# Optimization experiments

Hardware: AMD Instinct MI355X
Metric: run time of the kernel (lower is better)

## Reference

```python
import math
import jax
import jax.numpy as jnp
from jax import lax

D_MODEL = 2048
BATCH = 4
SEQ = 2048
DEPTH = 4

A_W = D_MODEL // 2
A_GROUPS = 8
A_GW = A_W // A_GROUPS
CHUNK = 128
B_W = D_MODEL // 2
HY_ORDER = 2
HY_EMB = 33
HY_FW = 64
HY_MIN_DECAY = -math.log(1e-2) / 1.5
HY_MAX_DECAY = -math.log(1e-2) / 0.3
C_N = 64
C_W = D_MODEL // 2
C_H = C_W // C_N
W_LORA = 48
A_LORA = 48
V_LORA = 32
G_LORA = 128
N_DIR = 2
N_BRANCH = 3
C_IN = 3 * C_W + G_LORA + N_DIR * W_LORA + N_DIR * A_LORA
N_IN = 2 * A_W + 3 * B_W + C_IN + N_BRANCH * D_MODEL
D_FF = -(-8 * D_MODEL // (3 * 256)) * 256
RMS_EPS = 1e-6
LN_EPS = 1e-5
GN_EPS = 64e-5


def rms_norm(x, g):
    xf = x.astype(jnp.float32)
    y = xf * lax.rsqrt(jnp.mean(xf * xf, axis=-1, keepdims=True) + RMS_EPS)
    return (y * g.astype(jnp.float32)).astype(x.dtype)


def norm_last(x, eps):
    xf = x.astype(jnp.float32)
    mu = jnp.mean(xf, axis=-1, keepdims=True)
    var = jnp.mean(jnp.square(xf - mu), axis=-1, keepdims=True)
    return (xf - mu) * lax.rsqrt(var + eps)


def shift_prev(z):
    return jnp.pad(z[:, :-1], ((0, 0), (1, 0), (0, 0)))


def shift_next(z):
    return jnp.pad(z[:, 1:], ((0, 0), (0, 1), (0, 0)))


def spatial_gating(u_raw, v_raw, ln_g, ln_b, ws, bs):
    bsz, seq, _ = u_raw.shape
    u = jax.nn.gelu(u_raw, approximate=False)
    v = jax.nn.gelu(v_raw, approximate=False)
    v = (norm_last(v, LN_EPS) * ln_g.astype(jnp.float32) + ln_b.astype(jnp.float32)).astype(u.dtype)
    vc = v.reshape(bsz, seq // CHUNK, CHUNK, A_GROUPS, A_GW)
    s = jnp.einsum('gpq,bcqgd->bcpgd', ws, vc) + bs.T[:, :, None]
    return u * s.reshape(bsz, seq, A_W)


def hyena_filter_spectrum(seq, w1, b1, w2, b2, w3, b3, w4, freq, log_decay):
    w1, b1, w2, b2, w3, b3, w4, freq, log_decay = (
        p.astype(jnp.float32) for p in (w1, b1, w2, b2, w3, b3, w4, freq, log_decay))
    t = jnp.linspace(0.0, 1.0, seq, dtype=jnp.float32)[:, None]
    bands = (HY_EMB - 1) // 2
    fr = jnp.linspace(1e-4, bands - 1, bands, dtype=jnp.float32)
    ang = (2.0 * math.pi / seq) * jnp.arange(seq, dtype=jnp.float32)[:, None] * fr[None, :]
    feats = jnp.concatenate([t, jnp.cos(ang), -jnp.sin(ang)], axis=-1)
    z = jnp.sin(freq * (feats @ w1 + b1))
    z = jnp.sin(freq * (z @ w2 + b2))
    z = jnp.sin(freq * (z @ w3 + b3))
    h = (z @ w4).reshape(seq, N_DIR, HY_ORDER, B_W)
    h = h * jnp.exp(-t[:, :, None, None] * jnp.exp(log_decay)[None])
    h = h / jnp.sum(jnp.abs(h), axis=(0, 1), keepdims=True)
    taps = jnp.concatenate(
        [h[:, 0], jnp.zeros((1, HY_ORDER, B_W), jnp.float32), h[:0:-1, 1]], axis=0)
    return jnp.fft.rfft(taps, axis=0)


def long_conv(z, spec, skip):
    seq = z.shape[1]
    zf = jnp.fft.rfft(z.astype(jnp.float32), n=2 * seq, axis=1)
    y = jnp.fft.irfft(zf * spec[None], n=2 * seq, axis=1)[:, :seq]
    return (y + skip.astype(jnp.float32) * z.astype(jnp.float32)).astype(z.dtype)


def hyena_mixer(cols, conv_w, conv_b, w1, b1, w2, b2, w3, b3, w4, freq, log_decay, bias_d):
    zc = conv_w[0] * shift_prev(cols) + conv_w[1] * cols + conv_w[2] * shift_next(cols) + conv_b
    x1, x2, v = jnp.split(zc, 3, axis=-1)
    spec = hyena_filter_spectrum(cols.shape[1], w1, b1, w2, b2, w3, b3, w4, freq, log_decay)
    z = x1 * long_conv(v, spec[:, 0], bias_d[0])
    return x2 * long_conv(z, spec[:, 1], bias_d[1])


def to_scan(z_fwd, z_bwd):
    return jnp.stack([z_fwd, z_bwd[:, ::-1]], axis=0).transpose(2, 0, 1, 3, 4).astype(jnp.float32)


def wkv7_scan(r, w, k, v, a, b):
    s0 = jnp.zeros(r.shape[1:] + (C_N,), jnp.float32)

    def step(s, inp):
        r_t, w_t, k_t, v_t, a_t, b_t = inp
        sa = jnp.einsum('dbhij,dbhj->dbhi', s, a_t)
        s = s * w_t[..., None, :] + sa[..., :, None] * b_t[..., None, :] + v_t[..., :, None] * k_t[..., None, :]
        return s, jnp.einsum('dbhij,dbhj->dbhi', s, r_t)

    _, y = lax.scan(step, s0, (r, w, k, v, a, b))
    return y


def rwkv7_mixer(cols, v_first, v_mix, mu_prev, mu_next, w0, w2, a0, a2, g2, k_k, k_a, r_k, ln_g, ln_b):
    bsz, seq, _ = cols.shape
    c = cols + mu_prev * (shift_prev(cols) - cols) + mu_next * (shift_next(cols) - cols)
    r, k, v, gd, wd, ad = jnp.split(
        c, [C_W, 2 * C_W, 3 * C_W, 3 * C_W + G_LORA, 3 * C_W + G_LORA + N_DIR * W_LORA], axis=-1)
    wd = wd.reshape(bsz, seq, N_DIR, W_LORA)
    ad = ad.reshape(bsz, seq, N_DIR, A_LORA)
    w_log = -jax.nn.softplus(-(w0 + jnp.einsum('btdr,drc->btdc', jnp.tanh(wd), w2))) - 0.5
    decay = jnp.exp(-jnp.exp(w_log))
    a = jax.nn.sigmoid(a0 + jnp.einsum('btdr,drc->btdc', ad, a2))
    if v_mix is None:
        v_first = v
    else:
        v0, v1, v2 = v_mix
        v = v + (v_first - v) * jax.nn.sigmoid(v0 + (v @ v1) @ v2)
    g = jax.nn.sigmoid(gd) @ g2
    heads = (bsz, seq, C_H, C_N)
    dheads = (bsz, seq, N_DIR, C_H, C_N)
    kk = (k * k_k).reshape(heads).astype(jnp.float32)
    kk = kk / jnp.maximum(jnp.sqrt(jnp.sum(kk * kk, axis=-1, keepdims=True)), 1e-12)
    k_d = (k[:, :, None] * (1.0 + (a - 1.0) * k_a)).reshape(dheads)
    a_h = a.reshape(dheads)
    decay_h = decay.reshape(dheads)
    r_h = r.reshape(heads)
    v_h = v.reshape(heads)
    y = wkv7_scan(
        to_scan(r_h, r_h),
        to_scan(decay_h[:, :, 0], decay_h[:, :, 1]),
        to_scan(k_d[:, :, 0], k_d[:, :, 1]),
        to_scan(v_h, v_h),
        to_scan(-kk, -kk),
        to_scan(kk * a_h[:, :, 0], kk * a_h[:, :, 1]))
    y = (y[:, 0] + y[::-1, 1]).transpose(1, 0, 2, 3)
    y = norm_last(y, GN_EPS).reshape(bsz, seq, C_W) * ln_g.astype(jnp.float32) + ln_b.astype(jnp.float32)
    bonus = jnp.sum(r_h[:, :, None] * k_d * r_k, axis=(2, 4))[..., None] * v_h
    out = (y + bonus.reshape(bsz, seq, C_W).astype(jnp.float32)) * g.astype(jnp.float32)
    return out.astype(cols.dtype), v_first


def setup_inputs(seed: int = 0) -> dict:
    key = jax.random.key(seed)
    keys = iter(jax.random.split(key, 64))
    L = DEPTH

    def nrm(shape, scale):
        return scale * jax.random.normal(next(keys), shape, jnp.float32)

    def unif(shape, lo, hi):
        return jax.random.uniform(next(keys), shape, jnp.float32, lo, hi)

    return {
        'x': nrm((BATCH, SEQ, D_MODEL), 1.0),
        'norm_mix_g': 1.0 + nrm((L, D_MODEL), 0.02),
        'w_in': nrm((L, D_MODEL, N_IN), D_MODEL ** -0.5),
        'gm_ln_g': 1.0 + nrm((L, A_W), 0.02),
        'gm_ln_b': nrm((L, A_W), 0.02),
        'gm_ws': nrm((L, A_GROUPS, CHUNK, CHUNK), CHUNK ** -0.5),
        'gm_bs': 1.0 + nrm((L, A_GROUPS, CHUNK), 0.1),
        'hy_conv_w': nrm((L, 3, 3 * B_W), 0.5),
        'hy_conv_b': nrm((L, 3 * B_W), 0.02),
        'hy_w1': nrm((L, HY_EMB, HY_FW), HY_EMB ** -0.5),
        'hy_b1': nrm((L, HY_FW), 0.02),
        'hy_w2': nrm((L, HY_FW, HY_FW), HY_FW ** -0.5),
        'hy_b2': nrm((L, HY_FW), 0.02),
        'hy_w3': nrm((L, HY_FW, HY_FW), HY_FW ** -0.5),
        'hy_b3': nrm((L, HY_FW), 0.02),
        'hy_w4': nrm((L, HY_FW, N_DIR * HY_ORDER * B_W), HY_FW ** -0.5),
        'hy_freq': 1.0 + nrm((L, HY_FW), 0.1),
        'hy_log_decay': unif((L, N_DIR, HY_ORDER, B_W), math.log(HY_MIN_DECAY), math.log(HY_MAX_DECAY)),
        'hy_bias_d': nrm((L, HY_ORDER, B_W), 0.5),
        'rw_mu_prev': unif((L, C_IN), 0.0, 0.5),
        'rw_mu_next': unif((L, C_IN), 0.0, 0.5),
        'rw_w0': unif((L, N_DIR, C_W), -6.0, -1.0),
        'rw_w2': nrm((L, N_DIR, W_LORA, C_W), 0.5 * W_LORA ** -0.5),
        'rw_a0': nrm((L, N_DIR, C_W), 0.1),
        'rw_a2': nrm((L, N_DIR, A_LORA, C_W), A_LORA ** -0.5),
        'rw_v0': 1.0 + nrm((L - 1, C_W), 0.1),
        'rw_v1': nrm((L - 1, C_W, V_LORA), C_W ** -0.5),
        'rw_v2': nrm((L - 1, V_LORA, C_W), V_LORA ** -0.5),
        'rw_g2': nrm((L, G_LORA, C_W), G_LORA ** -0.5),
        'rw_k_k': 0.85 + nrm((L, C_W), 0.02),
        'rw_k_a': 1.0 + nrm((L, C_W), 0.02),
        'rw_r_k': nrm((L, C_H, C_N), 0.1),
        'rw_ln_g': 1.0 + nrm((L, C_W), 0.02),
        'rw_ln_b': nrm((L, C_W), 0.02),
        'w_branch_a': nrm((L, A_W, D_MODEL), A_W ** -0.5),
        'w_branch_b': nrm((L, B_W, D_MODEL), B_W ** -0.5),
        'w_branch_c': nrm((L, C_W, D_MODEL), C_W ** -0.5),
        'w_out': nrm((L, D_MODEL, D_MODEL), D_MODEL ** -0.5),
        'norm_ffn_g': 1.0 + nrm((L, D_MODEL), 0.02),
        'w_ffn_gate': nrm((L, D_MODEL, D_FF), D_MODEL ** -0.5),
        'w_ffn_up': nrm((L, D_MODEL, D_FF), D_MODEL ** -0.5),
        'w_ffn_down': nrm((L, D_FF, D_MODEL), D_FF ** -0.5),
        'norm_final_g': 1.0 + nrm((D_MODEL,), 0.02),
    }


def reference(x, norm_mix_g, w_in, gm_ln_g, gm_ln_b, gm_ws, gm_bs, hy_conv_w, hy_conv_b,
              hy_w1, hy_b1, hy_w2, hy_b2, hy_w3, hy_b3, hy_w4, hy_freq, hy_log_decay, hy_bias_d,
              rw_mu_prev, rw_mu_next, rw_w0, rw_w2, rw_a0, rw_a2, rw_v0, rw_v1, rw_v2, rw_g2,
              rw_k_k, rw_k_a, rw_r_k, rw_ln_g, rw_ln_b, w_branch_a, w_branch_b, w_branch_c, w_out,
              norm_ffn_g, w_ffn_gate, w_ffn_up, w_ffn_down, norm_final_g):
    bsz, seq, _ = x.shape
    v_first = None
    for l in range(DEPTH):
        h = rms_norm(x, norm_mix_g[l])
        proj = h @ w_in[l]
        a_cols, b_cols, c_cols, gate_cols = jnp.split(
            proj, [2 * A_W, 2 * A_W + 3 * B_W, 2 * A_W + 3 * B_W + C_IN], axis=-1)
        u, v = jnp.split(a_cols, 2, axis=-1)
        y_a = spatial_gating(u, v, gm_ln_g[l], gm_ln_b[l], gm_ws[l], gm_bs[l])
        y_b = hyena_mixer(b_cols, hy_conv_w[l], hy_conv_b[l], hy_w1[l], hy_b1[l], hy_w2[l], hy_b2[l],
                          hy_w3[l], hy_b3[l], hy_w4[l], hy_freq[l], hy_log_decay[l], hy_bias_d[l])
        v_mix = None if l == 0 else (rw_v0[l - 1], rw_v1[l - 1], rw_v2[l - 1])
        y_c, v_first = rwkv7_mixer(c_cols, v_first, v_mix, rw_mu_prev[l], rw_mu_next[l], rw_w0[l], rw_w2[l],
                                   rw_a0[l], rw_a2[l], rw_g2[l], rw_k_k[l], rw_k_a[l], rw_r_k[l],
                                   rw_ln_g[l], rw_ln_b[l])
        gates = jax.nn.sigmoid(gate_cols).reshape(bsz, seq, N_BRANCH, D_MODEL)
        merged = (gates[:, :, 0] * (y_a @ w_branch_a[l])
                  + gates[:, :, 1] * (y_b @ w_branch_b[l])
                  + gates[:, :, 2] * (y_c @ w_branch_c[l]))
        x = x + merged @ w_out[l]
        h = rms_norm(x, norm_ffn_g[l])
        x = x + (jax.nn.silu(h @ w_ffn_gate[l]) * (h @ w_ffn_up[l])) @ w_ffn_down[l]
    return rms_norm(x, norm_final_g)
```

## Files before the change

kernel.hip:

```cpp
#include <hip/hip_runtime.h>
#include <cstdio>
#include <cstdint>

#ifndef PROBE_DUP
#define PROBE_DUP -1
#endif
#ifndef MK_LAUNCH_PER_PHASE
#define MK_LAUNCH_PER_PHASE 0
#endif

#define GAS __attribute__((address_space(1)))
#define LAS __attribute__((address_space(3)))
typedef unsigned short bf16_t;
typedef short bf16x8 __attribute__((ext_vector_type(8)));
typedef float f32x4 __attribute__((ext_vector_type(4)));
typedef float f32x2 __attribute__((ext_vector_type(2)));
typedef unsigned u32x4 __attribute__((ext_vector_type(4)));
typedef unsigned u32x2 __attribute__((ext_vector_type(2)));

constexpr int NB = 4, T = 2048, M = NB * T, D = 2048, DEPTH = 4;
constexpr int AW = 1024, AG = 8, CHUNK = 128;
constexpr int BW = 1024;
constexpr int CW = 1024, CH = 16, CN = 64, WL = 48, AL = 48, VL = 32, GL = 128;
constexpr int CIN = 3 * CW + GL + 2 * WL + 2 * AL;
constexpr int CINP = 3584;
constexpr int NIN = 2 * AW + 3 * BW + CIN + 3 * D;
constexpr int DFF = 5632;
constexpr int HYF = 64, HYE = 33;
// ... 27 lines not shown
constexpr size_t WS_PG = WS_PC + (size_t)M * CINP * 2;
constexpr size_t WS_PB = WS_PG + (size_t)M * 6144 * 2;
constexpr size_t WS_STATS = WS_PB + (size_t)3072 * M * 2;
constexpr size_t WS_R = WS_STATS + 1 * MiB;
constexpr size_t ACT1K = (size_t)M * 1024 * 4;
constexpr size_t WS_V = WS_R + ACT1K;
constexpr size_t WS_AA = WS_V + ACT1K;
constexpr size_t WS_WD = WS_AA + ACT1K;
constexpr size_t WS_KD = WS_WD + 2 * ACT1K;
constexpr size_t WS_BD = WS_KD + 2 * ACT1K;
constexpr size_t WS_GG = WS_BD + 2 * ACT1K;
constexpr size_t WS_VFIRST = WS_GG + ACT1K;
constexpr size_t WS_YS = WS_VFIRST + ACT1K;
constexpr size_t WS_YA = WS_YS + 2 * ACT1K;
constexpr size_t WS_YB = WS_YA + (size_t)M * 1024 * 2;
constexpr size_t WS_YC = WS_YB + (size_t)M * 1024 * 2;
constexpr size_t WS_PBR = WS_YC + (size_t)M * 1024 * 2;
constexpr size_t WS_MERGED = WS_PBR + (size_t)3 * M * D * 2;
constexpr size_t WS_ACT = WS_MERGED + (size_t)M * D * 2;
constexpr size_t WS_WLORA = WS_ACT + (size_t)M * DFF * 2;
constexpr int LORA_K = 416;
constexpr size_t WLORA_L = (size_t)1024 * LORA_K * 2;
constexpr size_t WS_V1T = WS_WLORA + 4 * WLORA_L;
constexpr size_t WS_END = WS_V1T + 3 * (size_t)32 * 1024 * 2;

constexpr int CW_BAR = 4096;

constexpr int LDS_BYTES = 147456;
constexpr int LDS_MISC_OFF = 145408;
constexpr int NTHREADS = 512, NWAVES = 8;

__device__ __forceinline__ unsigned f2bf(float f) { unsigned u = __builtin_bit_cast(unsigned, f); return (u + 0x7fffu + ((u >> 16) & 1u)) >> 16; }
__device__ __forceinline__ unsigned pk2(float lo, float hi) { return f2bf(lo) | (f2bf(hi) << 16); }
__device__ __forceinline__ float bf2f(unsigned h) { return __builtin_bit_cast(float, h << 16); }
__device__ __forceinline__ float bflo(unsigned w) { return __builtin_bit_cast(float, w << 16); }
__device__ __forceinline__ float bfhi(unsigned w) { return __builtin_bit_cast(float, w & 0xffff0000u); }
__device__ __forceinline__ float wave_sum(float v) {
#pragma unroll
    for (int o = 1; o < 64; o <<= 1) v += __shfl_xor(v, o);
    return v;
}
__device__ __forceinline__ int opaque_tid() { int t = threadIdx.x; asm volatile("" : "+v"(t)); return t; }
template <int CTRL> __device__ __forceinline__ float dpp_mov(float v) { return __builtin_bit_cast(float, __builtin_amdgcn_update_dpp(0, __builtin_bit_cast(int, v), CTRL, 0xf, 0xf, true)); }
__device__ __forceinline__ float sigmoidf_(float x) { return 1.f / (1.f + __expf(-x)); }
__device__ __forceinline__ float gelu_exact(float x) { return 0.5f * x * (1.f + erff(x * 0.70710678118654752f)); }

#define XB_TMO      128
// ... 252 lines not shown
#undef PG8_STAGE
#undef PG8_LDA
#undef PG8_LDB
#undef PG8_MMA
#undef PG8_WAIT_V
#undef PG8_WAIT_L
#undef PG8_BAR
#undef PG8_SCHED
}
}

struct Args { const float* in[N_INPUTS]; float* out; unsigned char* ws; int ph_lo, ph_hi; };
constexpr int PTAB_OFF = LDS_MISC_OFF + 256;
struct PT {
    LAS unsigned char* lds;
    __device__ __forceinline__ unsigned long long raw(int i) const { const u32x2 v = *(const LAS u32x2*)(lds + PTAB_OFF + 8 * i);
        return ((unsigned long long)(unsigned)__builtin_amdgcn_readfirstlane((int)v.y) << 32) | (unsigned long long)(unsigned)__builtin_amdgcn_readfirstlane((int)v.x); }
    __device__ __forceinline__ const float* in(int i) const { return (const float*)raw(i); }
    __device__ __forceinline__ float* out() const { return (float*)raw(N_INPUTS); }
    __device__ __forceinline__ unsigned char* ws() const { return (unsigned char*)raw(N_INPUTS + 1); }
};

__device__ __forceinline__ void transpose_item(const float* W, int Nsrc, int k0, int n0, bf16_t* WT, int Kd, int drow0, LAS float* scr, int lane) {
#pragma unroll 8
    for (int i = 0; i < 32; ++i) { const int kk = 2 * i + (lane >> 5); scr[kk * 33 + (lane & 31)] = W[(size_t)(k0 + kk) * Nsrc + n0 + (lane & 31)]; }
    asm volatile("s_waitcnt lgkmcnt(0)" ::: "memory");
    const int c = lane & 7;
#pragma unroll
    for (int j = 0; j < 4; ++j) { const int n = (lane >> 3) + 8 * j; const LAS float* s = scr + (8 * c) * 33 + n;
        u32x4 o; o.x = pk2(s[0 * 33], s[1 * 33]); o.y = pk2(s[2 * 33], s[3 * 33]); o.z = pk2(s[4 * 33], s[5 * 33]); o.w = pk2(s[6 * 33], s[7 * 33]);
        *(u32x4*)(WT + (size_t)(drow0 + n) * Kd + k0 + 8 * c) = o; }
    asm volatile("s_waitcnt lgkmcnt(0)" ::: "memory");
}

constexpr int IT_WIN = 32 * 458, IT_BR = 16 * 64, IT_OUT = 32 * 64, IT_GU = 32 * 176, IT_DN = 88 * 64;
constexpr int IT_LAYER = IT_WIN + 3 * IT_BR + IT_OUT + 2 * IT_GU + IT_DN;

__device__ __forceinline__ void prologue_a(const PT& a, LAS unsigned char* lds) {
    unsigned char* ws = a.ws();
    const int tid = opaque_tid(), lane = tid & 63, wave = tid >> 6;
    const int gw = blockIdx.x * NWAVES + wave, NGW = gridDim.x * NWAVES;
    const size_t gt = (size_t)blockIdx.x * NTHREADS + tid, NGT = (size_t)gridDim.x * NTHREADS;
    { const f32x4* src = (const f32x4*)a.in(I_X); f32x4* dst = (f32x4*)(ws + WS_X);
      for (size_t i = gt; i < (size_t)M * D / 4; i += NGT) dst[i] = src[i]; }
    { for (int l = 0; l < DEPTH; ++l) { u32x4* p = (u32x4*)(ws + WS_WIN + l * WIN_L + (size_t)5440 * D * 2); const size_t n = (size_t)192 * D * 2 / 16;
        for (size_t i = gt; i < n; i += NGT) p[i] = (u32x4){0u, 0u, 0u, 0u}; } }
    LAS float* scr = (LAS float*)(lds + wave * 16384);
    for (int it = gw; it < DEPTH * IT_LAYER; it += NGW) {
        const int l = it / IT_LAYER; int r = it - l * IT_LAYER;
        if (r < IT_WIN) { const int kb = r / 458, nb = r % 458, n0 = nb * 32;
            int drow; if (n0 < 2048) drow = n0; else if (n0 < 5120) drow = NIN_MAIN + (n0 - 2048); else if (n0 < 8512) drow = 2048 + (n0 - 5120); else drow = 5632 + (n0 - 8512);
            transpose_item(a.in(I_W_IN) + (size_t)l * D * NIN, NIN, kb * 64, n0, (bf16_t*)(ws + WS_WIN + l * WIN_L), D, drow, scr, lane); continue; }
        r -= IT_WIN;
        if (r < 3 * IT_BR) { const int br = r / IT_BR; r -= br * IT_BR; const int kb = r / 64, nb = r % 64;
            const float* src = a.in(br == 0 ? I_W_BR_A : (br == 1 ? I_W_BR_B : I_W_BR_C)) + (size_t)l * 1024 * D;
            transpose_item(src, D, kb * 64, nb * 32, (bf16_t*)(ws + WS_WBR + l * WBR_L) + (size_t)br * D * 1024, 1024, nb * 32, scr, lane); continue; }
        r -= 3 * IT_BR;
        if (r < IT_OUT) { const int kb = r / 64, nb = r % 64;
            transpose_item(a.in(I_W_OUT) + (size_t)l * D * D, D, kb * 64, nb * 32, (bf16_t*)(ws + WS_WOUT + l * WOUT_L), D, nb * 32, scr, lane); continue; }
        r -= IT_OUT;
        if (r < 2 * IT_GU) { const int up = r / IT_GU; r -= up * IT_GU; const int kb = r / 176, nb = r % 176, n0 = nb * 32;
            const float* src = a.in(up ? I_W_FFN_UP : I_W_FFN_GATE) + (size_t)l * D * DFF;
            transpose_item(src, DFF, kb * 64, n0, (bf16_t*)(ws + WS_WGU + l * WGU_L), D, 256 * (n0 / 128) + (n0 % 128) + 128 * up, scr, lane); continue; }
        r -= 2 * IT_GU;
        { const int kb = r / 64, nb = r % 64;
            transpose_item(a.in(I_W_FFN_DOWN) + (size_t)l * DFF * D, D, kb * 64, nb * 32, (bf16_t*)(ws + WS_WDN + l * WDN_L), DFF, nb * 32, scr, lane); }
    }
    { bf16_t* WL = (bf16_t*)(ws + WS_WLORA);
      for (size_t i = gt; i < (size_t)DEPTH * 1024 * LORA_K; i += NGT) { const int l = (int)(i / (1024 * LORA_K)); const int rem = (int)(i - (size_t)l * 1024 * LORA_K); const int ch = rem / LORA_K, k = rem - ch * LORA_K;
          float v = 0.f;
          if (k < 256) { const int seg = k >> 6, r = k & 63, d = seg & 1; if (r < 48) v = (seg < 2 ? a.in(I_RW_W2) : a.in(I_RW_A2))[(((size_t)l * 2 + d) * 48 + r) * 1024 + ch]; }
          else if (k < 384) v = a.in(I_RW_G2)[((size_t)l * GL + (k - 256)) * 1024 + ch];
          else if (l > 0) v = a.in(I_RW_V2)[((size_t)(l - 1) * VL + (k - 384)) * 1024 + ch];
          WL[i] = (bf16_t)f2bf(v); }
      bf16_t* V1T = (bf16_t*)(ws + WS_V1T);
      for (size_t i = gt; i < (size_t)3 * 32 * 1024; i += NGT) { const int l1 = (int)(i >> 15), r = (int)(i >> 10) & 31, c = (int)(i & 1023);
          V1T[i] = (bf16_t)f2bf(a.in(I_RW_V1)[((size_t)l1 * 1024 + c) * VL + r]); } }
    for (int row = gw; row < DEPTH * T; row += NGW) {
        const int l = row / T, t = row % T, j = lane;
        float f = 0.f;
        if (lane == 0) f = (float)t / (float)(T - 1);
        else if (lane < HYE) { const int m = (lane - 1) & 15; const float fr = 1e-4f + (float)m * ((15.0f - 1e-4f) / 15.0f);
            const float ang = (6.283185307179586f / (float)T) * (float)t * fr; f = (lane <= 16) ? cosf(ang) : -sinf(ang); }
        const float fq = a.in(I_HY_FREQ)[l * HYF + j];
        float acc = a.in(I_HY_B1)[l * HYF + j];
        { const float* w = a.in(I_HY_W1) + (size_t)l * HYE * HYF;
          for (int i = 0; i < HYE; ++i) acc += __shfl(f, i) * w[i * HYF + j]; }
        float z = sinf(fq * acc);
        acc = a.in(I_HY_B2)[l * HYF + j];
        { const float* w = a.in(I_HY_W2) + (size_t)l * HYF * HYF;
          for (int i = 0; i < HYF; ++i) acc += __shfl(z, i) * w[i * HYF + j]; }
        z = sinf(fq * acc);
        acc = a.in(I_HY_B3)[l * HYF + j];
        { const float* w = a.in(I_HY_W3) + (size_t)l * HYF * HYF;
          for (int i = 0; i < HYF; ++i) acc += __shfl(z, i) * w[i * HYF + j]; }
        z = sinf(fq * acc);
        ((float*)(ws + WS_Z3))[(size_t)row * HYF + j] = z;
// ... 102 lines not shown
    float acc[8][4];
#pragma unroll
    for (int i = 0; i < 8; ++i)
#pragma unroll
        for (int j = 0; j < 4; ++j) acc[i][j] = 0.f;
    for (int q = 0; q < 128; ++q) {
        const f32x4 vv = *(const LAS f32x4*)(vn + q * 128 + 4 * dg);
        const f32x4 w0 = *(const LAS f32x4*)(wsT + q * 128 + 8 * pg), w1 = *(const LAS f32x4*)(wsT + q * 128 + 8 * pg + 4);
#pragma unroll
        for (int j = 0; j < 4; ++j) {
#pragma unroll
            for (int i = 0; i < 4; ++i) { acc[i][j] += w0[i] * vv[j]; acc[4 + i][j] += w1[i] * vv[j]; } }
    }
    const float* bs = a.in(I_GM_BS) + ((size_t)l * AG + g) * 128;
    bf16_t* YA = (bf16_t*)(ws + WS_YA);
#pragma unroll
    for (int i = 0; i < 8; ++i) { const int p = 8 * pg + i; const float bb = bs[p];
        const u32x2 uu = *(const u32x2*)(PA + (size_t)(tok0 + p) * 2048 + g * 128 + 4 * dg);
        const float y0 = bflo(uu.x) * (acc[i][0] + bb), y1 = bfhi(uu.x) * (acc[i][1] + bb), y2 = bflo(uu.y) * (acc[i][2] + bb), y3 = bfhi(uu.y) * (acc[i][3] + bb);
        u32x2 o; o.x = pk2(y0, y1); o.y = pk2(y2, y3);
        *(u32x2*)(YA + (size_t)(tok0 + p) * 1024 + g * 128 + 4 * dg) = o; }
}

__device__ __forceinline__ float hy_cv(const bf16_t* row, int t, float w0, float w1, float w2, float cb) {
    const float c = bf2f(row[t]); const float p = t > 0 ? bf2f(row[t - 1]) : 0.f; const float n = t < T - 1 ? bf2f(row[t + 1]) : 0.f;
    return w0 * p + w1 * c + w2 * n + cb;
}
__device__ __forceinline__ void hyena_unit(const PT& a, int l, int c, LAS unsigned char* lds) {
    unsigned char* ws = a.ws();
    const int tid = opaque_tid();
    LAS float* taps = (LAS float*)lds;
    LAS float* zin = taps + 4096;
    const bf16_t* PB = (const bf16_t*)(ws + WS_PB);
    const float* cw = a.in(I_HY_CONV_W) + (size_t)l * 3 * 3072; const float* cb = a.in(I_HY_CONV_B) + (size_t)l * 3072;
    const float* hf = (const float*)(ws + WS_HF) + (((size_t)l * 2 + 0) * 1024 + c) * 4096;
    const float bd0 = a.in(I_HY_BIAS_D)[(l * 2 + 0) * 1024 + c], bd1 = a.in(I_HY_BIAS_D)[(l * 2 + 1) * 1024 + c];
    __syncthreads();
    for (int e = tid; e < 4096; e += NTHREADS) taps[e] = hf[e];
    { const int ch = 2048 + c; const float w0 = cw[ch], w1 = cw[3072 + ch], w2 = cw[2 * 3072 + ch], b0 = cb[ch];
      for (int e = tid; e < T * 4; e += NTHREADS) { const int b = e >> 11, t = e & (T - 1); zin[t * 4 + b] = hy_cv(PB + (size_t)ch * M + b * T, t, w0, w1, w2, b0); } }
    __syncthreads();
    float acc[4][4];
#pragma unroll
    for (int order = 0; order < 2; ++order) {
#pragma unroll
        for (int i = 0; i < 4; ++i)
// ... 12 lines not shown
#pragma unroll
            for (int b = 0; b < 4; ++b) acc[i][b] += bd * zv[b]; }
        __syncthreads();
        const int ch = order == 0 ? c : 1024 + c;
        const float w0 = cw[ch], w1 = cw[3072 + ch], w2 = cw[2 * 3072 + ch], b0 = cb[ch];
        if (order == 0) {
#pragma unroll
            for (int i = 0; i < 4; ++i) { const int t = tid + NTHREADS * i; f32x4 o;
#pragma unroll
                for (int b = 0; b < 4; ++b) o[b] = acc[i][b] * hy_cv(PB + (size_t)ch * M + b * T, t, w0, w1, w2, b0);
                *(LAS f32x4*)(zin + t * 4) = o; }
            for (int e = tid; e < 4096; e += NTHREADS) taps[e] = hf[(size_t)1024 * 4096 + e];
            __syncthreads();
        } else {
            bf16_t* YB = (bf16_t*)(ws + WS_YB);
#pragma unroll
            for (int i = 0; i < 4; ++i) { const int t = tid + NTHREADS * i;
#pragma unroll
                for (int b = 0; b < 4; ++b) YB[(size_t)(b * T + t) * 1024 + c] = (bf16_t)f2bf(acc[i][b] * hy_cv(PB + (size_t)ch * M + b * T, t, w0, w1, w2, b0)); }
        }
    }
}

typedef float f32x16 __attribute__((ext_vector_type(16)));
constexpr int HYK_OFF = 0, HYZ_OFF = 65536, HYZ_PITCH = 320, HYT_OFF = HYZ_OFF + 25088;
__device__ __forceinline__ void hy_cv4(const bf16_t* row, int t0, float w0, float w1, float w2, float cb, float (&o)[4]) {
    const u32x2 x = *(const u32x2*)(row + t0);
    const float xm = t0 > 0 ? bf2f(row[t0 - 1]) : 0.f, xp = t0 + 4 < T ? bf2f(row[t0 + 4]) : 0.f;
    const float x0 = bflo(x.x), x1 = bfhi(x.x), x2 = bflo(x.y), x3 = bfhi(x.y);
    o[0] = w0 * xm + w1 * x0 + w2 * x1 + cb; o[1] = w0 * x0 + w1 * x1 + w2 * x2 + cb; o[2] = w0 * x1 + w1 * x2 + w2 * x3 + cb; o[3] = w0 * x2 + w1 * x3 + w2 * xp + cb;
}
__device__ __forceinline__ void hy_build_taps(LAS unsigned char* lds, const float* hf, int tid) {
    LAS float* tapf = (LAS float*)(lds + HYT_OFF);
    for (int e = tid; e < 1024; e += NTHREADS) *(LAS f32x4*)(tapf + 4 * e) = *(const f32x4*)(hf + 4 * e);
    __syncthreads();
#pragma unroll
    for (int i = 0; i < 8; ++i) { const int uid = tid + NTHREADS * i, yq = uid >> 3, sg = uid & 7; const int i0 = 4096 - 8 * yq + sg;
        float v[8];
#pragma unroll
        for (int e = 0; e < 8; ++e) { const int idx = i0 - e; v[e] = idx < 4096 ? tapf[idx] : 0.f; }
        u32x4 o; o.x = pk2(v[0], v[1]); o.y = pk2(v[2], v[3]); o.z = pk2(v[4], v[5]); o.w = pk2(v[6], v[7]);
        *(LAS u32x4*)(lds + HYK_OFF + uid * 16) = o; }
    __syncthreads();
}
__device__ __forceinline__ void hy_conv_mfma(LAS unsigned char* lds, int i0, int lane, f32x16& acc) {
    const int j = lane & 31, hh = lane >> 5, jq = j >> 3, jr = j & 7, bl = j >> 2, b = j & 3;
    const int dmin = i0 - 63;
// ... 317 lines not shown
        if (wave >= 4) { if (c + 1 < T / SC_TC) scan_stage_chunk(buf + ((c + 1) & 1) * SC_BUF_F, tid - 256, c + 1, dir, b, h, pa, pw, pb, pk, pr, pv); }
        else {
            const LAS float* cb = buf + (c & 1) * SC_BUF_F + cg * 8;
            const LAS float* vb = buf + (c & 1) * SC_BUF_F + 320 + row0;
#pragma unroll 4
            for (int s = 0; s < SC_TC; ++s) {
                const LAS float* p = cb + s * SC_STEP_F;
                const f32x4 a0 = *(const LAS f32x4*)(p), a1 = *(const LAS f32x4*)(p + 4), w0 = *(const LAS f32x4*)(p + 64), w1 = *(const LAS f32x4*)(p + 68);
                const f32x4 b0 = *(const LAS f32x4*)(p + 128), b1 = *(const LAS f32x4*)(p + 132), k0 = *(const LAS f32x4*)(p + 192), k1 = *(const LAS f32x4*)(p + 196);
                const f32x4 r0 = *(const LAS f32x4*)(p + 256), r1 = *(const LAS f32x4*)(p + 260);
                const f32x2 vv = *(const LAS f32x2*)(vb + s * SC_STEP_F);
                const float sa0 = red8d(dot8(S00, S01, a0, a1)), sa1 = red8d(dot8(S10, S11, a0, a1));
                S00 = S00 * w0 + sa0 * b0 + vv[0] * k0; S01 = S01 * w1 + sa0 * b1 + vv[0] * k1;
                S10 = S10 * w0 + sa1 * b0 + vv[1] * k0; S11 = S11 * w1 + sa1 * b1 + vv[1] * k1;
                const float y0 = red8d(dot8(S00, S01, r0, r1)), y1 = red8d(dot8(S10, S11, r0, r1));
                const int gs = c * SC_TC + s; const int tt = dir ? T - 1 - gs : gs;
                if (cg == 0) *(f32x2*)(Y + (size_t)(b * T + tt) * 1024 + h * 64 + row0) = (f32x2){y0, y1};
            }
        }
        __syncthreads();
    }
}

__device__ __forceinline__ void rwkv_post_phase(const PT& a, int l) {
    unsigned char* ws = a.ws();
    const int tid = opaque_tid();
    const float *Rb = (const float*)(ws + WS_R), *Vb = (const float*)(ws + WS_V), *Kb = (const float*)(ws + WS_KD), *Gb = (const float*)(ws + WS_GG), *Y = (const float*)(ws + WS_YS);
    bf16_t* YC = (bf16_t*)(ws + WS_YC);
    for (int tok = blockIdx.x; tok < M; tok += gridDim.x) {
#pragma unroll
        for (int half = 0; half < 2; ++half) {
            const int ch = tid + NTHREADS * half; const size_t o = (size_t)tok * 1024 + ch;
            const float y = Y[o] + Y[(size_t)M * 1024 + o];
            const float mu = wave_sum(y) * (1.f / 64.f); const float d = y - mu; const float var = wave_sum(d * d) * (1.f / 64.f);
            const float yn = d * (1.f / sqrtf(var + GN_EPS)) * a.in(I_RW_LN_G)[l * 1024 + ch] + a.in(I_RW_LN_B)[l * 1024 + ch];
            const float r = Rb[o]; const float bon = wave_sum(r * (Kb[o] + Kb[(size_t)M * 1024 + o]) * a.in(I_RW_R_K)[l * 1024 + ch]);
            const float out = (yn + bon * Vb[o]) * Gb[o];
            YC[o] = (bf16_t)f2bf(out);
        }
    }
}

__device__ __forceinline__ void merge_phase(const PT& a) {
    unsigned char* ws = a.ws();
    const size_t gt = (size_t)blockIdx.x * NTHREADS + opaque_tid(), NGT = (size_t)gridDim.x * NTHREADS;
    const bf16_t* PG = (const bf16_t*)(ws + WS_PG); const bf16_t* PBR = (const bf16_t*)(ws + WS_PBR); bf16_t* MG = (bf16_t*)(ws + WS_MERGED);
// ... 15 lines not shown

constexpr int PH_PRO_A = 0, PH_PRO_B = 1, PH_LAYER0 = 2, PH_PER_LAYER = 11, PH_FINAL = PH_LAYER0 + DEPTH * PH_PER_LAYER, N_PHASES = PH_FINAL + 1;

__global__ void __launch_bounds__(NTHREADS, 2) mk_fwd(Args args) {
    extern __shared__ __attribute__((aligned(16))) unsigned char lds_raw[];
    LAS unsigned char* lds = (LAS unsigned char*)lds_raw;
    const int tid = threadIdx.x;
    volatile LAS unsigned* misc = (volatile LAS unsigned*)(lds + LDS_MISC_OFF);
    if (tid < 64) misc[tid] = 0u;
    if (tid < 64) {   LAS unsigned long long* tab = (LAS unsigned long long*)(lds + PTAB_OFF);
        unsigned long long v = 0ull;
#pragma unroll
        for (int i = 0; i < N_INPUTS; ++i) v = (tid == i) ? (unsigned long long)args.in[i] : v;
        v = (tid == N_INPUTS) ? (unsigned long long)args.out : v;
        v = (tid == N_INPUTS + 1) ? (unsigned long long)args.ws : v;
        tab[tid] = v; }
    __syncthreads();
    const PT pt{lds};
    XcdBarrier bar = xcd_barrier_post((unsigned*)(pt.ws() + WS_CTL) + CW_BAR, misc + 8);
    const int lo = args.ph_lo, hi = args.ph_hi;
    const int G = gridDim.x, bid = blockIdx.x;
#define IN(k) (lo <= (k) && (k) < hi)
#define SEAM(k) do { if ((k) + 1 < hi) xcd_barrier(bar); } while (0)
#define REP(k) for (int rep_ = 0; rep_ < ((PROBE_DUP == (k)) ? 2 : 1); ++rep_)

    if (IN(PH_PRO_A)) { REP(100) { prologue_a(pt, lds); if (PROBE_DUP == 100) __syncthreads(); } SEAM(PH_PRO_A); }
    if (IN(PH_PRO_B)) { REP(101) prologue_b(pt, lds); SEAM(PH_PRO_B); }

#pragma unroll 1
    for (int l = 0; l < DEPTH; ++l) {
        const int p0 = PH_LAYER0 + l * PH_PER_LAYER;
        unsigned char* ws = pt.ws();
        float* X = (float*)(ws + WS_X); bf16_t* Hb = (bf16_t*)(ws + WS_H);
        if (IN(p0 + 0)) { REP(0) { rmsnorm_phase(X, pt.in(I_NORM_MIX_G) + l * D, Hb, nullptr); } SEAM(p0 + 0); }
        if (IN(p0 + 1)) { REP(1) {
            const bf16_t* W = (const bf16_t*)(ws + WS_WIN + l * WIN_L);
            pg8::SegOrder S{Hb, W, M / 256, NIN_MAIN / 256, W + (size_t)NIN_MAIN * D, Hb, 3 * BW / 256, M / 256, G, bid};
            pg8::EpiInProj E{(bf16_t*)(ws + WS_PA), (bf16_t*)(ws + WS_PC), (bf16_t*)(ws + WS_PG), (bf16_t*)(ws + WS_PB)};
            pg8::gemm_phase<pg8::EpiInProj>(lds, D, S, E);
            } SEAM(p0 + 1);
        }
        if (IN(p0 + 2)) { REP(2) {
            gmlp_stats_phase((const bf16_t*)(ws + WS_PA), (float*)(ws + WS_STATS));
            for (int u = bid; u < M / 32; u += G) rwkv_prep_unit2(pt, l, u, lds);
            } SEAM(p0 + 2);
        }
        if (IN(p0 + 3)) { REP(3) {
            if (G >= 256) {
                if (bid < 128) wkv_scan_seq2(pt, bid, lds);
                else { const int ob = bid - 128, on = G - 128;
                    for (int c = ob; c < BW; c += on) hyena_unit2(pt, l, c, lds);
                    for (int u = ob; u < 512; u += on) gmlp_unit(pt, l, u, lds); }
            } else {
                for (int s = bid; s < 128; s += G) wkv_scan_seq2(pt, s, lds);
                for (int c = bid; c < BW; c += G) hyena_unit2(pt, l, c, lds);
                for (int u = bid; u < 512; u += G) gmlp_unit(pt, l, u, lds);
            }
            } SEAM(p0 + 3);
        }
        if (IN(p0 + 4)) { REP(4) { rwkv_post_phase(pt, l); } SEAM(p0 + 4); }
        if (IN(p0 + 5)) { REP(5) {
            const bf16_t* W = (const bf16_t*)(ws + WS_WBR + l * WBR_L);
#pragma unroll 1
            for (int br = 0; br < 3; ++br) {
                const bf16_t* Y = (const bf16_t*)(ws + (br == 0 ? WS_YA : (br == 1 ? WS_YB : WS_YC)));
                pg8::SegOrder S{Y, W + (size_t)br * D * 1024, M / 256, D / 256, Y, W, 0, 0, G, bid};
                pg8::EpiBf16 E{(bf16_t*)(ws + WS_PBR) + (size_t)br * M * D, D, 0, 8};
                pg8::gemm_phase<pg8::EpiBf16>(lds, 1024, S, E);
            }
            } SEAM(p0 + 5);
        }
        if (IN(p0 + 6)) { REP(6) { merge_phase(pt); } SEAM(p0 + 6); }
        if (IN(p0 + 7)) { REP(7) {
            const bf16_t* Mg = (const bf16_t*)(ws + WS_MERGED); const bf16_t* W = (const bf16_t*)(ws + WS_WOUT + l * WOUT_L);
            pg8::SegOrder S{Mg, W, M / 256, D / 256, Mg, W, 0, 0, G, bid};
            pg8::EpiResidual E{X, D};
            pg8::gemm_phase<pg8::EpiResidual>(lds, D, S, E);
            } SEAM(p0 + 7);
        }
// ... 44 lines not shown
```

Measured before the change: 10.27 ms.

## Overlap next-layer weight conversion with scan, add MFMA gMLP and pipelined WKV scan

Per-layer weight transposition/conversion moves out of the prologue and runs on the non-scan blocks during the mixer phase of the previous layer, so it overlaps with the latency-bound WKV scan. The gMLP spatial mixing becomes an MFMA 32x32x16 bf16 matmul using pre-converted bf16 mixing weights. A new WKV scan uses warp specialisation: four waves stage the next chunk and reduce outputs while four waves run the recurrence on double-buffered LDS. Transpose loads are vectorised, and the probe macro changes to a bitmask. Together these add LDS pressure and extra workspace, and shift the load balance between scan and non-scan blocks.

```diff
diff --git a/kernel.hip b/kernel.hip
--- a/kernel.hip
+++ b/kernel.hip
@@ -2,8 +2,8 @@
 #include <cstdio>
 #include <cstdint>
 
-#ifndef PROBE_DUP
-#define PROBE_DUP -1
+#ifndef PROBE_MASK
+#define PROBE_MASK 0
 #endif
 #ifndef MK_LAUNCH_PER_PHASE
 #define MK_LAUNCH_PER_PHASE 0
@@ -77,7 +77,8 @@
 constexpr int LORA_K = 416;
 constexpr size_t WLORA_L = (size_t)1024 * LORA_K * 2;
 constexpr size_t WS_V1T = WS_WLORA + 4 * WLORA_L;
-constexpr size_t WS_END = WS_V1T + 3 * (size_t)32 * 1024 * 2;
+constexpr size_t WS_GWS = WS_V1T + 3 * (size_t)32 * 1024 * 2;
+constexpr size_t WS_END = WS_GWS + (size_t)DEPTH * AG * 128 * 128 * 2;
 
 constexpr int CW_BAR = 4096;
 
@@ -376,8 +377,12 @@
 };
 
 __device__ __forceinline__ void transpose_item(const float* W, int Nsrc, int k0, int n0, bf16_t* WT, int Kd, int drow0, LAS float* scr, int lane) {
-#pragma unroll 8
-    for (int i = 0; i < 32; ++i) { const int kk = 2 * i + (lane >> 5); scr[kk * 33 + (lane & 31)] = W[(size_t)(k0 + kk) * Nsrc + n0 + (lane & 31)]; }
+    f32x4 v[8];
+    const int c4 = (lane & 7) * 4, kr = lane >> 3;
+#pragma unroll
+    for (int i = 0; i < 8; ++i) v[i] = *(const f32x4*)(W + (size_t)(k0 + kr + 8 * i) * Nsrc + n0 + c4);
+#pragma unroll
+    for (int i = 0; i < 8; ++i) { LAS float* s = scr + (kr + 8 * i) * 33 + c4; s[0] = v[i][0]; s[1] = v[i][1]; s[2] = v[i][2]; s[3] = v[i][3]; }
     asm volatile("s_waitcnt lgkmcnt(0)" ::: "memory");
     const int c = lane & 7;
 #pragma unroll
@@ -390,18 +395,11 @@
 constexpr int IT_WIN = 32 * 458, IT_BR = 16 * 64, IT_OUT = 32 * 64, IT_GU = 32 * 176, IT_DN = 88 * 64;
 constexpr int IT_LAYER = IT_WIN + 3 * IT_BR + IT_OUT + 2 * IT_GU + IT_DN;
 
-__device__ __forceinline__ void prologue_a(const PT& a, LAS unsigned char* lds) {
-    unsigned char* ws = a.ws();
-    const int tid = opaque_tid(), lane = tid & 63, wave = tid >> 6;
-    const int gw = blockIdx.x * NWAVES + wave, NGW = gridDim.x * NWAVES;
-    const size_t gt = (size_t)blockIdx.x * NTHREADS + tid, NGT = (size_t)gridDim.x * NTHREADS;
-    { const f32x4* src = (const f32x4*)a.in(I_X); f32x4* dst = (f32x4*)(ws + WS_X);
-      for (size_t i = gt; i < (size_t)M * D / 4; i += NGT) dst[i] = src[i]; }
-    { for (int l = 0; l < DEPTH; ++l) { u32x4* p = (u32x4*)(ws + WS_WIN + l * WIN_L + (size_t)5440 * D * 2); const size_t n = (size_t)192 * D * 2 / 16;
-        for (size_t i = gt; i < n; i += NGT) p[i] = (u32x4){0u, 0u, 0u, 0u}; } }
+__device__ __forceinline__ void convert_layer_weights(const PT& a, LAS unsigned char* lds, int l, int gw, int NGW, int wave, int lane) {
+    unsigned char* ws = a.ws();
     LAS float* scr = (LAS float*)(lds + wave * 16384);
-    for (int it = gw; it < DEPTH * IT_LAYER; it += NGW) {
-        const int l = it / IT_LAYER; int r = it - l * IT_LAYER;
+    for (int r0 = gw; r0 < IT_LAYER; r0 += NGW) {
+        int r = r0;
         if (r < IT_WIN) { const int kb = r / 458, nb = r % 458, n0 = nb * 32;
             int drow; if (n0 < 2048) drow = n0; else if (n0 < 5120) drow = NIN_MAIN + (n0 - 2048); else if (n0 < 8512) drow = 2048 + (n0 - 5120); else drow = 5632 + (n0 - 8512);
             transpose_item(a.in(I_W_IN) + (size_t)l * D * NIN, NIN, kb * 64, n0, (bf16_t*)(ws + WS_WIN + l * WIN_L), D, drow, scr, lane); continue; }
@@ -420,6 +418,18 @@
         { const int kb = r / 64, nb = r % 64;
             transpose_item(a.in(I_W_FFN_DOWN) + (size_t)l * DFF * D, D, kb * 64, nb * 32, (bf16_t*)(ws + WS_WDN + l * WDN_L), DFF, nb * 32, scr, lane); }
     }
+}
+
+__device__ __forceinline__ void prologue_a(const PT& a, LAS unsigned char* lds) {
+    unsigned char* ws = a.ws();
+    const int tid = opaque_tid(), lane = tid & 63, wave = tid >> 6;
+    const int gw = blockIdx.x * NWAVES + wave, NGW = gridDim.x * NWAVES;
+    const size_t gt = (size_t)blockIdx.x * NTHREADS + tid, NGT = (size_t)gridDim.x * NTHREADS;
+    { const f32x4* src = (const f32x4*)a.in(I_X); f32x4* dst = (f32x4*)(ws + WS_X);
+      for (size_t i = gt; i < (size_t)M * D / 4; i += NGT) dst[i] = src[i]; }
+    { for (int l = 0; l < DEPTH; ++l) { u32x4* p = (u32x4*)(ws + WS_WIN + l * WIN_L + (size_t)5440 * D * 2); const size_t n = (size_t)192 * D * 2 / 16;
+        for (size_t i = gt; i < n; i += NGT) p[i] = (u32x4){0u, 0u, 0u, 0u}; } }
+    convert_layer_weights(a, lds, 0, gw, NGW, wave, lane);
     { bf16_t* WL = (bf16_t*)(ws + WS_WLORA);
       for (size_t i = gt; i < (size_t)DEPTH * 1024 * LORA_K; i += NGT) { const int l = (int)(i / (1024 * LORA_K)); const int rem = (int)(i - (size_t)l * 1024 * LORA_K); const int ch = rem / LORA_K, k = rem - ch * LORA_K;
           float v = 0.f;
@@ -427,6 +437,7 @@
           else if (k < 384) v = a.in(I_RW_G2)[((size_t)l * GL + (k - 256)) * 1024 + ch];
           else if (l > 0) v = a.in(I_RW_V2)[((size_t)(l - 1) * VL + (k - 384)) * 1024 + ch];
           WL[i] = (bf16_t)f2bf(v); }
+      { bf16_t* GW = (bf16_t*)(ws + WS_GWS); const float* gsrc = a.in(I_GM_WS); for (size_t i = gt; i < (size_t)DEPTH * AG * 128 * 128; i += NGT) GW[i] = (bf16_t)f2bf(gsrc[i]); }
       bf16_t* V1T = (bf16_t*)(ws + WS_V1T);
       for (size_t i = gt; i < (size_t)3 * 32 * 1024; i += NGT) { const int l1 = (int)(i >> 15), r = (int)(i >> 10) & 31, c = (int)(i & 1023);
           V1T[i] = (bf16_t)f2bf(a.in(I_RW_V1)[((size_t)l1 * 1024 + c) * VL + r]); } }
@@ -575,6 +586,44 @@
         *(u32x2*)(YA + (size_t)(tok0 + p) * 1024 + g * 128 + 4 * dg) = o; }
 }
 
+typedef float f32x16 __attribute__((ext_vector_type(16)));
+constexpr int GM_PITCH = 272;
+__device__ __forceinline__ void gmlp_unit2(const PT& a, int l, int u, LAS unsigned char* lds) {
+    unsigned char* ws = a.ws();
+    const int tid = opaque_tid(), lane = tid & 63, wave = __builtin_amdgcn_readfirstlane(tid >> 6);
+    const int g = u & 7, ck = u >> 3, tok0 = ck * CHUNK;
+    const bf16_t* PA = (const bf16_t*)(ws + WS_PA); const float* stats = (const float*)(ws + WS_STATS);
+    const float* lng = a.in(I_GM_LN_G) + l * AW + g * 128; const float* lnb = a.in(I_GM_LN_B) + l * AW + g * 128;
+    __syncthreads();
+    for (int e = tid; e < 128 * 32; e += NTHREADS) { const int q = e >> 5, d4 = (e & 31) * 4;
+        const u32x2 x = *(const u32x2*)(PA + (size_t)(tok0 + q) * 2048 + 1024 + g * 128 + d4);
+        const float mu = stats[2 * (tok0 + q)], rs = stats[2 * (tok0 + q) + 1];
+        const f32x4 gg = *(const f32x4*)(lng + d4), bb = *(const f32x4*)(lnb + d4);
+        const float v0 = (bflo(x.x) - mu) * rs * gg[0] + bb[0], v1 = (bfhi(x.x) - mu) * rs * gg[1] + bb[1], v2 = (bflo(x.y) - mu) * rs * gg[2] + bb[2], v3 = (bfhi(x.y) - mu) * rs * gg[3] + bb[3];
+        LAS unsigned char* p = lds + d4 * GM_PITCH + q * 2;
+        *(LAS bf16_t*)(p) = (bf16_t)f2bf(v0); *(LAS bf16_t*)(p + GM_PITCH) = (bf16_t)f2bf(v1); *(LAS bf16_t*)(p + 2 * GM_PITCH) = (bf16_t)f2bf(v2); *(LAS bf16_t*)(p + 3 * GM_PITCH) = (bf16_t)f2bf(v3); }
+    __syncthreads();
+    const int pt_ = wave & 3, dt0 = (wave >> 2) * 2, n = lane & 31, hh = lane >> 5;
+    const bf16_t* wrow = (const bf16_t*)(ws + WS_GWS) + (((size_t)l * AG + g) * 128 + pt_ * 32 + n) * 128 + 8 * hh;
+    f32x16 acc0, acc1;
+#pragma unroll
+    for (int r = 0; r < 16; ++r) { acc0[r] = 0.f; acc1[r] = 0.f; }
+    const LAS unsigned char* b0p = lds + (dt0 * 32 + n) * GM_PITCH + 16 * hh;
+#pragma unroll
+    for (int ks = 0; ks < 8; ++ks) { const bf16x8 af = *(const bf16x8*)(wrow + ks * 16);
+        const bf16x8 bf0 = *(const LAS bf16x8*)(b0p + ks * 32), bf1 = *(const LAS bf16x8*)(b0p + 32 * GM_PITCH + ks * 32);
+        acc0 = __builtin_amdgcn_mfma_f32_32x32x16_bf16(af, bf0, acc0, 0, 0, 0);
+        acc1 = __builtin_amdgcn_mfma_f32_32x32x16_bf16(af, bf1, acc1, 0, 0, 0); }
+    const float* bs = a.in(I_GM_BS) + ((size_t)l * AG + g) * 128;
+    bf16_t* YA = (bf16_t*)(ws + WS_YA);
+#pragma unroll
+    for (int r = 0; r < 16; ++r) { const int p = pt_ * 32 + (r & 3) + 8 * (r >> 2) + 4 * hh; const float bb = bs[p];
+        const size_t o = (size_t)(tok0 + p) * 2048 + g * 128 + dt0 * 32 + n;
+        const float u0 = bf2f(PA[o]), u1 = bf2f(PA[o + 32]);
+        const size_t oy = (size_t)(tok0 + p) * 1024 + g * 128 + dt0 * 32 + n;
+        YA[oy] = (bf16_t)f2bf(u0 * (acc0[r] + bb)); YA[oy + 32] = (bf16_t)f2bf(u1 * (acc1[r] + bb)); }
+}
+
 __device__ __forceinline__ float hy_cv(const bf16_t* row, int t, float w0, float w1, float w2, float cb) {
     const float c = bf2f(row[t]); const float p = t > 0 ? bf2f(row[t - 1]) : 0.f; const float n = t < T - 1 ? bf2f(row[t + 1]) : 0.f;
     return w0 * p + w1 * c + w2 * n + cb;
@@ -633,7 +682,6 @@
     }
 }
 
-typedef float f32x16 __attribute__((ext_vector_type(16)));
 constexpr int HYK_OFF = 0, HYZ_OFF = 65536, HYZ_PITCH = 320, HYT_OFF = HYZ_OFF + 25088;
 __device__ __forceinline__ void hy_cv4(const bf16_t* row, int t0, float w0, float w1, float w2, float cb, float (&o)[4]) {
     const u32x2 x = *(const u32x2*)(row + t0);
@@ -997,6 +1045,79 @@
     }
 }
 
+constexpr int S3_TC = 16, S3_BUF_F = S3_TC * SC_STEP_F;
+constexpr int S3_YOFF = 2 * S3_BUF_F * 4, S3_YBUF = S3_TC * 4 * 64 * 8;
+struct ScanVec { f32x4 a0, a1, w0, w1, b0, b1, k0, k1, r0, r1; f32x2 v; };
+__device__ __forceinline__ void scan_lds_load(ScanVec& x, const LAS float* p, const LAS float* pv) {
+    x.a0 = *(const LAS f32x4*)(p); x.a1 = *(const LAS f32x4*)(p + 4); x.w0 = *(const LAS f32x4*)(p + 64); x.w1 = *(const LAS f32x4*)(p + 68);
+    x.b0 = *(const LAS f32x4*)(p + 128); x.b1 = *(const LAS f32x4*)(p + 132); x.k0 = *(const LAS f32x4*)(p + 192); x.k1 = *(const LAS f32x4*)(p + 196);
+    x.r0 = *(const LAS f32x4*)(p + 256); x.r1 = *(const LAS f32x4*)(p + 260); x.v = *(const LAS f32x2*)(pv);
+}
+__device__ __forceinline__ void scan_stage_chunk3(LAS float* dst, int lt, int c, int dir, int b, int h, const float* pa, const float* pw, const float* pb, const float* pk, const float* pr, const float* pv) {
+    f32x4 val[6];
+#pragma unroll
+    for (int i = 0; i < 6; ++i) { const int e = lt + 256 * i; const int step = e / 96, rem = e - 96 * step, vec = rem >> 4, q = rem & 15;
+        const int gs = c * S3_TC + step; const int tt = dir ? T - 1 - gs : gs;
+        const float* base = vec == 0 ? pa : (vec == 1 ? pw : (vec == 2 ? pb : (vec == 3 ? pk : (vec == 4 ? pr : pv))));
+        val[i] = *(const f32x4*)(base + (size_t)(b * T + tt) * 1024 + h * 64 + q * 4); }
+#pragma unroll
+    for (int i = 0; i < 6; ++i) { const int e = lt + 256 * i; const int step = e / 96, rem = e - 96 * step;
+        *(LAS f32x4*)(dst + step * SC_STEP_F + rem * 4) = val[i]; }
+}
+__device__ __forceinline__ void scan_reduce_y(const LAS unsigned char* yb, int lt, int c, int dir, int b, int h, float* Y) {
+#pragma unroll
+    for (int i = 0; i < 2; ++i) { const int e = lt + 256 * i; const int s = e >> 5, wv = (e >> 3) & 3, rp = e & 7;
+        const LAS f32x4* p = (const LAS f32x4*)(yb + ((s * 4 + wv) * 64 + rp * 8) * 8);
+        const f32x4 q0 = p[0], q1 = p[1], q2 = p[2], q3 = p[3];
+        const float y0 = ((q0[0] + q0[2]) + (q1[0] + q1[2])) + ((q2[0] + q2[2]) + (q3[0] + q3[2]));
+        const float y1 = ((q0[1] + q0[3]) + (q1[1] + q1[3])) + ((q2[1] + q2[3]) + (q3[1] + q3[3]));
+        const int gs = c * S3_TC + s; const int tt = dir ? T - 1 - gs : gs;
+        *(f32x2*)(Y + (size_t)(b * T + tt) * 1024 + h * 64 + wv * 16 + 2 * rp) = (f32x2){y0, y1}; }
+}
+__device__ __forceinline__ void scan_step(f32x4& S00, f32x4& S01, f32x4& S10, f32x4& S11, const ScanVec& x, LAS f32x2* yp) {
+    const float sa0 = red8d(dot8(S00, S01, x.a0, x.a1)), sa1 = red8d(dot8(S10, S11, x.a0, x.a1));
+    S00 = S00 * x.w0 + sa0 * x.b0 + x.v[0] * x.k0; S01 = S01 * x.w1 + sa0 * x.b1 + x.v[0] * x.k1;
+    S10 = S10 * x.w0 + sa1 * x.b0 + x.v[1] * x.k0; S11 = S11 * x.w1 + sa1 * x.b1 + x.v[1] * x.k1;
+    *yp = (f32x2){dot8(S00, S01, x.r0, x.r1), dot8(S10, S11, x.r0, x.r1)};
+}
+__device__ __forceinline__ void wkv_scan_seq3(const PT& a, int seq, LAS unsigned char* lds) {
+    unsigned char* ws = a.ws();
+    const int tid = opaque_tid(), lane = tid & 63, wave = __builtin_amdgcn_readfirstlane(tid >> 6);
+    const int dir = seq >> 6, b = (seq >> 4) & 3, h = seq & 15;
+    LAS float* buf = (LAS float*)lds;
+    const float *pr = (const float*)(ws + WS_R), *pv = (const float*)(ws + WS_V), *pa = (const float*)(ws + WS_AA);
+    const float *pw = (const float*)(ws + WS_WD) + (size_t)dir * M * 1024, *pk = (const float*)(ws + WS_KD) + (size_t)dir * M * 1024, *pb = (const float*)(ws + WS_BD) + (size_t)dir * M * 1024;
+    float* Y = (float*)(ws + WS_YS) + (size_t)dir * M * 1024;
+    const int cg = lane & 7, row0 = (wave & 3) * 16 + 2 * (lane >> 3);
+    f32x4 S00 = {0.f, 0.f, 0.f, 0.f}, S01 = S00, S10 = S00, S11 = S00;
+    constexpr int NCH = T / S3_TC;
+    __syncthreads();
+    if (wave >= 4) scan_stage_chunk3(buf, tid - 256, 0, dir, b, h, pa, pw, pb, pk, pr, pv);
+    __syncthreads();
+#pragma unroll 1
+    for (int c = 0; c < NCH; ++c) {
+        if (wave >= 4) {
+            if (c + 1 < NCH) scan_stage_chunk3(buf + ((c + 1) & 1) * S3_BUF_F, tid - 256, c + 1, dir, b, h, pa, pw, pb, pk, pr, pv);
+            if (c > 0) scan_reduce_y(lds + S3_YOFF + ((c - 1) & 1) * S3_YBUF, tid - 256, c - 1, dir, b, h, Y);
+        } else {
+            const LAS float* cb = buf + (c & 1) * S3_BUF_F + cg * 8;
+            const LAS float* vb = buf + (c & 1) * S3_BUF_F + 320 + row0;
+            LAS f32x2* yp = (LAS f32x2*)(lds + S3_YOFF + (c & 1) * S3_YBUF) + wave * 64 + lane;
+            ScanVec x0, x1;
+            scan_lds_load(x0, cb, vb);
+#pragma unroll
+            for (int s = 0; s < S3_TC; s += 2) {
+                scan_lds_load(x1, cb + (s + 1) * SC_STEP_F, vb + (s + 1) * SC_STEP_F);
+                scan_step(S00, S01, S10, S11, x0, yp + s * 256);
+                if (s + 2 < S3_TC) scan_lds_load(x0, cb + (s + 2) * SC_STEP_F, vb + (s + 2) * SC_STEP_F);
+                scan_step(S00, S01, S10, S11, x1, yp + (s + 1) * 256);
+            }
+        }
+        __syncthreads();
+    }
+    if (wave >= 4) scan_reduce_y(lds + S3_YOFF + ((NCH - 1) & 1) * S3_YBUF, tid - 256, NCH - 1, dir, b, h, Y);
+}
+
 __device__ __forceinline__ void rwkv_post_phase(const PT& a, int l) {
     unsigned char* ws = a.ws();
     const int tid = opaque_tid();
@@ -1058,10 +1179,10 @@
     const int G = gridDim.x, bid = blockIdx.x;
 #define IN(k) (lo <= (k) && (k) < hi)
 #define SEAM(k) do { if ((k) + 1 < hi) xcd_barrier(bar); } while (0)
-#define REP(k) for (int rep_ = 0; rep_ < ((PROBE_DUP == (k)) ? 2 : 1); ++rep_)
-
-    if (IN(PH_PRO_A)) { REP(100) { prologue_a(pt, lds); if (PROBE_DUP == 100) __syncthreads(); } SEAM(PH_PRO_A); }
-    if (IN(PH_PRO_B)) { REP(101) prologue_b(pt, lds); SEAM(PH_PRO_B); }
+#define REP(k) for (int rep_ = 0; rep_ < (((PROBE_MASK >> (k)) & 1) ? 2 : 1); ++rep_)
+
+    if (IN(PH_PRO_A)) { REP(11) { prologue_a(pt, lds); } SEAM(PH_PRO_A); }
+    if (IN(PH_PRO_B)) { REP(12) prologue_b(pt, lds); SEAM(PH_PRO_B); }
 
 #pragma unroll 1
     for (int l = 0; l < DEPTH; ++l) {
@@ -1083,14 +1204,17 @@
         }
         if (IN(p0 + 3)) { REP(3) {
             if (G >= 256) {
-                if (bid < 128) wkv_scan_seq2(pt, bid, lds);
+                if (bid < 128) { REP(14) wkv_scan_seq3(pt, bid, lds); }
                 else { const int ob = bid - 128, on = G - 128;
+                    REP(13) {
                     for (int c = ob; c < BW; c += on) hyena_unit2(pt, l, c, lds);
-                    for (int u = ob; u < 512; u += on) gmlp_unit(pt, l, u, lds); }
+                    for (int u = ob; u < 512; u += on) gmlp_unit2(pt, l, u, lds); }
+                    if (l + 1 < DEPTH) { __syncthreads(); const int tid_ = opaque_tid(); convert_layer_weights(pt, lds, l + 1, ob * NWAVES + (tid_ >> 6), on * NWAVES, tid_ >> 6, tid_ & 63); } }
             } else {
-                for (int s = bid; s < 128; s += G) wkv_scan_seq2(pt, s, lds);
+                for (int s = bid; s < 128; s += G) wkv_scan_seq3(pt, s, lds);
                 for (int c = bid; c < BW; c += G) hyena_unit2(pt, l, c, lds);
-                for (int u = bid; u < 512; u += G) gmlp_unit(pt, l, u, lds);
+                for (int u = bid; u < 512; u += G) gmlp_unit2(pt, l, u, lds);
+                if (l + 1 < DEPTH) { __syncthreads(); const int tid_ = opaque_tid(); convert_layer_weights(pt, lds, l + 1, bid * NWAVES + (tid_ >> 6), G * NWAVES, tid_ >> 6, tid_ & 63); }
             }
             } SEAM(p0 + 3);
         }
```

Result: faster. 8.935 ms (-13.0%).
